# Kernel tuning notes

Hardware: AMD Instinct MI355X
Metric: run time of the kernel (lower is better)

The kernel has to match this reference:

```python
"""Two-layer hybrid streaming-encoder trunk with sandwich RMSNorm.

Layer 0 (even): one combined input projection feeds two parallel head groups:
  A) LFM2-style gated short convolution  y = B * conv3(C * h)  (1024 channels, 8 groups of 128)
  B) chunked attention over the own chunk + 8 previous chunks with a clipped
     relative-position bias per head (8 heads x 128)
  Outputs are concatenated and sent through one output projection.
Layer 1 (odd): one combined input projection feeds two parallel head groups:
  C) HGRN2 gated linear recurrence with state expansion and a per-layer lower
     bound on the forget gate (8 heads, expand 128, dv 128), chunkwise form
  D) GLA linear attention with a low-rank data-dependent decay
     (4 heads, dk 128, dv 256), chunkwise form
  Outputs are concatenated and sent through one output projection.
Every layer: h += RMSNorm_post(mixer(RMSNorm_pre(h))); h += RMSNorm_post(MLP(RMSNorm_pre(h)))
with a squared-ReLU MLP of hidden width 4*D_MODEL.

Input x: (BATCH, SEQ, D_MODEL) float32.  Output: (BATCH, SEQ, D_MODEL).
"""
import jax, jax.numpy as jnp
from jax import lax
import numpy as np

D_MODEL = 2048
BATCH = 4
SEQ = 4096
DEPTH = 2

CHUNK = 64
EPS = 1e-6
MIX_HALF = D_MODEL // 2

CONV_WIDTH = 3
CONV_DIM = MIX_HALF
ATT_HEADS = 8
ATT_HEAD_DIM = MIX_HALF // ATT_HEADS
ATT_PAST_CHUNKS = 8
ATT_BAND = (ATT_PAST_CHUNKS + 1) * CHUNK
REL_CLIP = 256
REL_TABLE = (CHUNK - 1) + REL_CLIP + 1

HGRN_HEADS = 8
HGRN_EXPAND = 128
HGRN_DK_TOTAL = HGRN_HEADS * HGRN_EXPAND
HGRN_DV_TOTAL = MIX_HALF
HGRN_DV = HGRN_DV_TOTAL // HGRN_HEADS
GLA_HEADS = 4
GLA_DV_TOTAL = MIX_HALF
GLA_DK_TOTAL = GLA_DV_TOTAL // 2
GLA_DK = GLA_DK_TOTAL // GLA_HEADS
GLA_DV = GLA_DV_TOTAL // GLA_HEADS
GLA_GATE_RANK = 16
GLA_GATE_NORMALIZER = 16.0

EVEN_SIZES = (CONV_DIM, CONV_DIM, CONV_DIM, MIX_HALF, MIX_HALF, MIX_HALF)
ODD_SIZES = (HGRN_DK_TOTAL, HGRN_DK_TOTAL, HGRN_DV_TOTAL, HGRN_DV_TOTAL,
             GLA_DK_TOTAL, GLA_DK_TOTAL, GLA_DV_TOTAL, GLA_DV_TOTAL, GLA_GATE_RANK)
EVEN_IN = 3 * CONV_DIM + 3 * MIX_HALF
ODD_IN = 2 * HGRN_DK_TOTAL + 2 * HGRN_DV_TOTAL + 2 * GLA_DK_TOTAL + 2 * GLA_DV_TOTAL + GLA_GATE_RANK
D_FF = 4 * D_MODEL
N_EVEN = (DEPTH + 1) // 2
N_ODD = DEPTH // 2


def rmsnorm(x, g):
    x32 = x.astype(jnp.float32)
    y = x32 * lax.rsqrt(jnp.mean(x32 * x32, axis=-1, keepdims=True) + EPS)
    return (y * g.astype(jnp.float32)).astype(x.dtype)


def split_cols(t, sizes):
    idx = [int(v) for v in np.cumsum(sizes)[:-1]]
    return jnp.split(t, idx, axis=-1)


def short_conv_mixer(b_gate, c_gate, h, conv_w):
    u = c_gate * h
    s = u.shape[1]
    up = jnp.pad(u, ((0, 0), (CONV_WIDTH - 1, 0), (0, 0)))
    y = conv_w[0] * up[:, 0:s]
    for j in range(1, CONV_WIDTH):
        y = y + conv_w[j] * up[:, j:j + s]
    return b_gate * y


def chunked_band_attention(q, k, v, rel_bias):
    b, s, h, dh = q.shape
    nc = s // CHUNK
    pad = ((0, 0), (ATT_PAST_CHUNKS * CHUNK, 0), (0, 0), (0, 0))
    kp = jnp.pad(k, pad).reshape(b, nc + ATT_PAST_CHUNKS, CHUNK, h, dh)
    vp = jnp.pad(v, pad).reshape(b, nc + ATT_PAST_CHUNKS, CHUNK, h, dh)
    k_band = jnp.concatenate([kp[:, j:j + nc] for j in range(ATT_PAST_CHUNKS + 1)], axis=2)
    v_band = jnp.concatenate([vp[:, j:j + nc] for j in range(ATT_PAST_CHUNKS + 1)], axis=2)
    qc = q.reshape(b, nc, CHUNK, h, dh)
    scores = jnp.einsum('bnqhd,bnkhd->bhnqk', qc, k_band).astype(jnp.float32) * (dh ** -0.5)
    qi = np.arange(CHUNK)[:, None]
    ki = np.arange(ATT_BAND)[None, :]
    rel = ATT_PAST_CHUNKS * CHUNK + qi - ki
    idx = np.clip(rel, -(CHUNK - 1), REL_CLIP) + (CHUNK - 1)
    bias = rel_bias[:, idx].astype(jnp.float32)
    valid = (np.arange(nc)[:, None] + ki // CHUNK) >= ATT_PAST_CHUNKS
    scores = scores + bias[None, :, None]
    scores = jnp.where(valid[None, None, :, None, :], scores, -1e30)
    p = jax.nn.softmax(scores, axis=-1).astype(v.dtype)
    o = jnp.einsum('bhnqk,bnkhd->bnqhd', p, v_band)
    return o.reshape(b, s, h * dh)


def chunk_gated_recurrence(q, k, v, log_a):
    out_dtype = v.dtype
    b, s, h, dk = q.shape
    dv = v.shape[-1]
    nc = s // CHUNK

    def to_chunks(t):
        return t.astype(jnp.float32).reshape(b, nc, CHUNK, h, t.shape[-1]).transpose(1, 0, 3, 2, 4)

    qc, kc, vc = to_chunks(q), to_chunks(k), to_chunks(v)
    bc = jnp.cumsum(to_chunks(log_a), axis=3)
    causal = np.tril(np.ones((CHUNK, CHUNK), dtype=bool))[:, :, None]

    def step(state, inp):
        q_, k_, v_, b_ = inp
        diff = b_[:, :, :, None, :] - b_[:, :, None, :, :]
        decay = jnp.exp(jnp.where(causal, diff, -jnp.inf))
        scores = jnp.einsum('bhtd,bhsd,bhtsd->bhts', q_, k_, decay)
        o = jnp.einsum('bhts,bhse->bhte', scores, v_) + jnp.einsum('bhtd,bhde->bhte', q_ * jnp.exp(b_), state)
        b_last = b_[:, :, -1:, :]
        state = jnp.exp(b_last[:, :, 0, :])[..., None] * state + jnp.einsum('bhsd,bhse->bhde', k_ * jnp.exp(b_last - b_), v_)
        return state, o

    s0 = jnp.zeros((b, h, dk, dv), jnp.float32)
    _, o = lax.scan(step, s0, (qc, kc, vc, bc))
    return o.transpose(1, 0, 3, 2, 4).reshape(b, s, h, dv).astype(out_dtype)


def hgrn2_mixer(q_raw, f_raw, i_raw, g_raw, lb, norm_g):
    b, s, _ = q_raw.shape
    q = jax.nn.silu(q_raw).reshape(b, s, HGRN_HEADS, HGRN_EXPAND)
    f = lb + (1.0 - lb) * jax.nn.sigmoid(f_raw.astype(jnp.float32))
    log_f = jnp.log(f).reshape(b, s, HGRN_HEADS, HGRN_EXPAND)
    k = (1.0 - f).reshape(b, s, HGRN_HEADS, HGRN_EXPAND)
    i = i_raw.reshape(b, s, HGRN_HEADS, HGRN_DV)
    o = chunk_gated_recurrence(q, k, i, log_f)
    o = rmsnorm(o, norm_g.reshape(HGRN_HEADS, HGRN_DV)).reshape(b, s, HGRN_DV_TOTAL)
    return o * jax.nn.silu(g_raw)


def gla_mixer(q_raw, k_raw, v_raw, r_raw, a_lr, wa2, ba, norm_g):
    b, s, _ = q_raw.shape
    q = q_raw.reshape(b, s, GLA_HEADS, GLA_DK) * (GLA_DK ** -0.5)
    k = k_raw.reshape(b, s, GLA_HEADS, GLA_DK)
    v = v_raw.reshape(b, s, GLA_HEADS, GLA_DV)
    log_a = jax.nn.log_sigmoid((a_lr @ wa2 + ba).astype(jnp.float32)) / GLA_GATE_NORMALIZER
    o = chunk_gated_recurrence(q, k, v, log_a.reshape(b, s, GLA_HEADS, GLA_DK))
    o = rmsnorm(o, norm_g.reshape(GLA_HEADS, GLA_DV)).reshape(b, s, GLA_DV_TOTAL)
    return o * jax.nn.silu(r_raw)


def setup_inputs(seed: int = 0) -> dict:
    key = jax.random.key(seed)
    ks = jax.random.split(key, 16)
    f32 = jnp.float32
    nrm = lambda k, shape, sc: jax.random.normal(k, shape, f32) * sc
    return {
        "x": nrm(ks[0], (BATCH, SEQ, D_MODEL), 1.0),
        "norm_g": 1.0 + nrm(ks[1], (DEPTH, 4, D_MODEL), 0.02),
        "even_w_in": nrm(ks[2], (N_EVEN, D_MODEL, EVEN_IN), D_MODEL ** -0.5),
        "even_conv_w": nrm(ks[3], (N_EVEN, CONV_WIDTH, CONV_DIM), CONV_WIDTH ** -0.5),
        "even_rel_bias": nrm(ks[4], (N_EVEN, ATT_HEADS, REL_TABLE), 0.1),
        "even_w_out": nrm(ks[5], (N_EVEN, D_MODEL, D_MODEL), D_MODEL ** -0.5),
        "odd_w_in": nrm(ks[6], (N_ODD, D_MODEL, ODD_IN), D_MODEL ** -0.5),
        "hgrn_lb": nrm(ks[7], (DEPTH, HGRN_DK_TOTAL), 0.5),
        "hgrn_norm_g": 1.0 + nrm(ks[8], (N_ODD, HGRN_DV_TOTAL), 0.02),
        "gla_wa2": nrm(ks[9], (N_ODD, GLA_GATE_RANK, GLA_DK_TOTAL), GLA_GATE_RANK ** -0.5),
        "gla_ba": nrm(ks[10], (N_ODD, GLA_DK_TOTAL), 0.01),
        "gla_norm_g": 1.0 + nrm(ks[11], (N_ODD, GLA_DV_TOTAL), 0.02),
        "odd_w_out": nrm(ks[12], (N_ODD, D_MODEL, D_MODEL), D_MODEL ** -0.5),
        "mlp_w1": nrm(ks[13], (DEPTH, D_MODEL, D_FF), D_MODEL ** -0.5),
        "mlp_w2": nrm(ks[14], (DEPTH, D_FF, D_MODEL), D_FF ** -0.5),
    }


def reference(x, norm_g, even_w_in, even_conv_w, even_rel_bias, even_w_out,
              odd_w_in, hgrn_lb, hgrn_norm_g, gla_wa2, gla_ba, gla_norm_g, odd_w_out,
              mlp_w1, mlp_w2):
    b, s, _ = x.shape
    lb_soft = jax.nn.softmax(hgrn_lb.astype(jnp.float32), axis=0)
    lb_all = jnp.cumsum(lb_soft, axis=0) - lb_soft[0]
    h = x
    for l in range(DEPTH):
        g = norm_g[l]
        u = rmsnorm(h, g[0])
        if l % 2 == 0:
            e = l // 2
            proj = u @ even_w_in[e]
            b_gate, c_gate, hc, q, k, v = split_cols(proj, EVEN_SIZES)
            ya = short_conv_mixer(b_gate, c_gate, hc, even_conv_w[e])
            shp = (b, s, ATT_HEADS, ATT_HEAD_DIM)
            yb = chunked_band_attention(q.reshape(shp), k.reshape(shp), v.reshape(shp), even_rel_bias[e])
            y = jnp.concatenate([ya, yb], axis=-1) @ even_w_out[e]
        else:
            o_i = l // 2
            proj = u @ odd_w_in[o_i]
            hq, hf, hi, hg, gq, gk, gv, gr, ga = split_cols(proj, ODD_SIZES)
            yc = hgrn2_mixer(hq, hf, hi, hg, lb_all[l], hgrn_norm_g[o_i])
            yd = gla_mixer(gq, gk, gv, gr, ga, gla_wa2[o_i], gla_ba[o_i], gla_norm_g[o_i])
            y = jnp.concatenate([yc, yd], axis=-1) @ odd_w_out[o_i]
        h = h + rmsnorm(y, g[1])
        u = rmsnorm(h, g[2])
        z = jnp.square(jax.nn.relu(u @ mlp_w1[l])) @ mlp_w2[l]
        h = h + rmsnorm(z, g[3])
    return h
```

## Files before the change

### kernel.hip

```cpp
#include <hip/hip_runtime.h>
#include <hip/hip_cooperative_groups.h>
#include <cstdio>
namespace cg = cooperative_groups;

#ifndef ONE_LAUNCH
#define ONE_LAUNCH 1
#endif

typedef unsigned short bf16_t;
typedef short bf16x8 __attribute__((ext_vector_type(8)));
typedef float f32x4 __attribute__((ext_vector_type(4)));
typedef unsigned u32x4 __attribute__((ext_vector_type(4)));
typedef unsigned u32x2 __attribute__((ext_vector_type(2)));
#define LAS __attribute__((address_space(3)))

constexpr int DM = 2048, NTOK = 16384, SEQ = 4096, DFF = 8192;
constexpr int LDE = 5120;
constexpr int LDO = 5376;
constexpr float EPS = 1e-6f;

constexpr size_t WS_WOUT = 0;
constexpr size_t WS_W1 = 8388608;
constexpr size_t WS_W2 = WS_W1 + 33554432;
constexpr size_t WS_U = WS_W2 + 33554432;
constexpr size_t WS_BIG = WS_U + 67108864;
constexpr size_t WS_WIN = WS_BIG + 268435456;
constexpr size_t WS_YZ = WS_WIN + 30408704;
constexpr size_t WS_VT_E = WS_BIG + (size_t)NTOK * LDE * 2;
constexpr size_t WS_VT_O = WS_BIG + (size_t)NTOK * LDO * 2;
constexpr size_t WS_ST = WS_VT_O + 67108864;
constexpr size_t WS_DEC = WS_ST + 134217728;
constexpr size_t WS_BAR = WS_DEC + 3072 * 128 * 4;
constexpr size_t WS_RS = WS_BAR + 16384;
constexpr size_t WS_END = WS_RS + 65536;

constexpr int LDS_BYTES = 131072 + 4096;

__device__ __forceinline__ float bf2f(bf16_t v) { return __uint_as_float(((unsigned)v) << 16); }
typedef float f32x2 __attribute__((ext_vector_type(2)));
typedef __bf16 bf16x2v __attribute__((ext_vector_type(2)));
__device__ __forceinline__ unsigned pk2(float lo, float hi) { f32x2 v = {lo, hi}; bf16x2v b = __builtin_convertvector(v, bf16x2v); return __builtin_bit_cast(unsigned, b); }
__device__ __forceinline__ bf16_t f2bf(float f) { return __builtin_bit_cast(bf16_t, (__bf16)f); }
__device__ __forceinline__ float wave_sum(float v) {
#pragma unroll
    for (int o = 1; o < 64; o <<= 1) v += __shfl_xor(v, o);
    return v;
}
__device__ __forceinline__ float frcp(float x) { return __builtin_amdgcn_rcpf(x); }
__device__ __forceinline__ float sigmoidf_(float x) { return frcp(1.f + __expf(-x)); }
#define LDS_WAIT() asm volatile("s_waitcnt lgkmcnt(0)" ::: "memory")
__device__ __forceinline__ float dpp_f(float v, int ctrl_sel) {
    const int x = __float_as_int(v); int y;
    if (ctrl_sel == 0) y = __builtin_amdgcn_update_dpp(x, x, 0xB1, 0xF, 0xF, false);
    else if (ctrl_sel == 1) y = __builtin_amdgcn_update_dpp(x, x, 0x4E, 0xF, 0xF, false);
    else if (ctrl_sel == 2) y = __builtin_amdgcn_update_dpp(x, x, 0x141, 0xF, 0xF, false);
    else y = __builtin_amdgcn_update_dpp(x, x, 0x140, 0xF, 0xF, false);
    return __int_as_float(y);
}
__device__ __forceinline__ float row16_max(float v) { v = fmaxf(v, dpp_f(v, 0)); v = fmaxf(v, dpp_f(v, 1)); v = fmaxf(v, dpp_f(v, 2)); v = fmaxf(v, dpp_f(v, 3)); return v; }
__device__ __forceinline__ float row16_sum(float v) { v += dpp_f(v, 0); v += dpp_f(v, 1); v += dpp_f(v, 2); v += dpp_f(v, 3); return v; }

namespace pg8 {
constexpr int BM = 256, BK = 64, HALF = 128, HTB = HALF * BK * 2, STAGE_BYTES = 8 * HTB, NXCD = 8, WGM = 8;
__host__ __device__ __forceinline__ int lds_byte(int r, int c) { const int st = (r >> 4) * 2 + (c >> 5), rr = r & 15, cc = c & 31, ob = rr * 64 + cc * 2; return st * 1024 + (ob ^ (((ob >> 9) & 1) << 5)); }
__host__ __device__ __forceinline__ void stage_rc(int b, int& R, int& C) { const int st = b / 1024, sb = b % 1024, swz = sb ^ (((sb >> 9) & 1) << 5); R = (st >> 1) * 16 + swz / 64; C = (st & 1) * 32 + (swz % 64) / 2; }
__host__ __device__ __forceinline__ int perm32(int rho) { const int n = rho >> 4, i = rho & 15; return 8 * (i >> 2) + 4 * n + (i & 3); }
struct Unit { int pm, pn; };
struct Gemm { const bf16_t* A; const bf16_t* Bt; int M, N, K; };
struct StaticOrder {
    int nM, nN, nwg, G, c;
    __device__ void init(int M, int N, int G_, int c_) { nM = M / BM; nN = N / BM; nwg = nM * nN; G = G_; c = c_; }
    __device__ bool next(int i, Unit& u) const {
        const long L = (long)i * G + c; if (L >= nwg) return false;
        int wgid = (int)L; { const int q = nwg / NXCD, r = nwg % NXCD, xcd = wgid % NXCD, off = wgid / NXCD; wgid = (xcd < r ? xcd * (q + 1) : r * (q + 1) + (xcd - r) * q) + off; }
        const int nig = WGM * nN, gid = wgid / nig, fm = gid * WGM, gsz = (nM - fm) < WGM ? (nM - fm) : WGM;
        u.pm = fm + ((wgid % nig) % gsz); u.pn = (wgid % nig) / gsz; return true;
    }
};
template <int ACT, int RS> struct EpiB {
    static constexpr bool PERM = true;
    bf16_t* O; int ldc; const float* rs;
    __device__ __forceinline__ void load_rs(const Unit& u, int wr, int fr, float (&rsv)[8]) const {
        if (RS == 1) {
#pragma unroll
            for (int q = 0; q < 8; ++q) rsv[q] = rs[u.pm * BM + wr * 64 + fr + (q >> 2) * HALF + (q & 3) * 16]; }
    }
    __device__ __forceinline__ void operator()(const f32x4 (&acc)[2][2][4][2], const Unit& u, int wr, int wc, int fr, int fq, const float (&rsv)[8]) const {
        const int row0 = u.pm * BM + wr * 64 + fr, col0 = u.pn * BM + wc * 32 + 8 * fq;
        f32x4 cs[2][2];
        if (RS == 2) {
#pragma unroll
            for (int bj = 0; bj < 2; ++bj) { cs[bj][0] = *(const f32x4*)(rs + col0 + bj * HALF); cs[bj][1] = *(const f32x4*)(rs + col0 + bj * HALF + 4); } }
#pragma unroll
        for (int ai = 0; ai < 2; ++ai)
#pragma unroll
            for (int m = 0; m < 4; ++m) { const int row = row0 + ai * HALF + m * 16; bf16_t* rowp = O + (size_t)row * ldc + col0;
                float rsc = 1.f; if (RS == 1) rsc = rsv[ai * 4 + m];
#pragma unroll
                for (int bj = 0; bj < 2; ++bj) { f32x4 v0 = acc[ai][bj][m][0], v1 = acc[ai][bj][m][1];
                    if (RS == 1) { v0 *= rsc; v1 *= rsc; }
                    if (RS == 2) { v0 *= cs[bj][0]; v1 *= cs[bj][1]; }
                    if (ACT == 1) {
#pragma unroll
                        for (int j = 0; j < 4; ++j) { float a = fmaxf(v0[j], 0.f), b = fmaxf(v1[j], 0.f); v0[j] = a * a; v1[j] = b * b; } }
                    u32x4 w; w.x = pk2(v0[0], v0[1]); w.y = pk2(v0[2], v0[3]); w.z = pk2(v1[0], v1[1]); w.w = pk2(v1[2], v1[3]);
                    *(u32x4*)(rowp + bj * HALF) = w; } }
    }
};

template <class Epi, class Sched>
__device__ __forceinline__ void gemm_phase(LAS unsigned char* lds, const Gemm g, const Sched& S, const Epi& E) {
    const int tid = threadIdx.x, wid = __builtin_amdgcn_readfirstlane(tid >> 6), lane = tid & 63, wr = wid >> 2, wc = wid & 3, fr = lane & 15, fq = lane >> 4;
    const int K = g.K, nt = K / BK;
    unsigned voffA[2], voffB[2];
#pragma unroll
    for (int i = 0; i < 2; ++i) { int R, C; stage_rc(tid * 16 + i * 8192, R, C); const int Rb = Epi::PERM ? ((R & ~31) + perm32(R & 31)) : R;
        voffA[i] = (unsigned)(R * K + C) * 2u; voffB[i] = (unsigned)(Rb * K + C) * 2u; }
    const size_t kstep = (size_t)(BK * 2);
    const size_t hstep = (size_t)HALF * K * 2;
    const size_t tstep = 2 * hstep;
    const unsigned ldsw = (unsigned)wid * 1024u;
    const int aoff = lds_byte(wr * 64 + fr, fq * 8), boff = lds_byte(wc * 32 + fr, fq * 8);
#define PG8_SA(b, h) (((b) * 2 + (h)) * HTB)
#define PG8_SB(b, h) ((4 + (b) * 2 + (h)) * HTB)
#define PG8_STAGE(bufoff, gbase, voff) do { _Pragma("unroll") for (int _i = 0; _i < 2; ++_i) \
        __builtin_amdgcn_global_load_lds((const unsigned*)((const char*)(gbase) + (voff)[_i]), (LAS unsigned*)(lds + (bufoff) + ldsw + _i * 8192), 16, 0, 0); } while (0)
#define PG8_LDA(dst, b, h) do { _Pragma("unroll") for (int m = 0; m < 4; ++m) _Pragma("unroll") for (int k = 0; k < 2; ++k) dst[m][k] = *(const LAS bf16x8*)(lds + PG8_SA(b, h) + aoff + m * 2048 + k * 1024); } while (0)
#define PG8_LDB(dst, b, h) do { _Pragma("unroll") for (int n = 0; n < 2; ++n) _Pragma("unroll") for (int k = 0; k < 2; ++k) dst[n][k] = *(const LAS bf16x8*)(lds + PG8_SB(b, h) + boff + n * 2048 + k * 1024); } while (0)
#define PG8_MMA(ai, bj, At, Bt) do { __builtin_amdgcn_s_setprio(1); _Pragma("unroll") for (int m = 0; m < 4; ++m) _Pragma("unroll") for (int n = 0; n < 2; ++n) _Pragma("unroll") for (int k = 0; k < 2; ++k) \
        acc[ai][bj][m][n] = __builtin_amdgcn_mfma_f32_16x16x32_bf16(Bt[n][k], At[m][k], acc[ai][bj][m][n], 0, 0, 0); __builtin_amdgcn_s_setprio(0); } while (0)
#define PG8_WAIT_V(n) asm volatile("s_waitcnt vmcnt(" #n ")" ::: "memory")
#define PG8_WAIT_L(n) asm volatile("s_waitcnt lgkmcnt(" #n ")" ::: "memory")
#define PG8_BAR __builtin_amdgcn_s_barrier()
#define PG8_SCHED __builtin_amdgcn_sched_barrier(0)
    Unit cur, nxt; int ui = 0;
    if (!S.next(0, cur)) return;
    f32x4 acc[2][2][4][2];
#pragma unroll
    for (int a = 0; a < 2; ++a)
#pragma unroll
        for (int b = 0; b < 2; ++b)
#pragma unroll
            for (int m = 0; m < 4; ++m)
#pragma unroll
                for (int n = 0; n < 2; ++n) acc[a][b][m][n] = (f32x4){0.f, 0.f, 0.f, 0.f};
    bf16x8 At[4][2], B0[2][2], B1[2][2];
    const char* cA = (const char*)g.A + (size_t)cur.pm * tstep; const char* cB = (const char*)g.Bt + (size_t)cur.pn * tstep;
    float rsv[8] = {1.f, 1.f, 1.f, 1.f, 1.f, 1.f, 1.f, 1.f};
    E.load_rs(cur, wr, fr, rsv);
    PG8_STAGE(PG8_SB(0, 0), cB, voffB); PG8_STAGE(PG8_SB(0, 1), cB + hstep, voffB); PG8_STAGE(PG8_SA(0, 0), cA, voffA); PG8_STAGE(PG8_SA(0, 1), cA + hstep, voffA);
    if (wr == 1) PG8_BAR;
    PG8_WAIT_V(2); PG8_BAR;
    PG8_STAGE(PG8_SB(1, 0), cB + kstep, voffB); PG8_STAGE(PG8_SA(1, 0), cA + kstep, voffA); PG8_STAGE(PG8_SB(1, 1), cB + hstep + kstep, voffB);
    PG8_WAIT_V(6); PG8_BAR;
    for (;;) {
        const bool has_next = S.next(ui + 1, nxt);
        const char* nA = has_next ? (const char*)g.A + (size_t)nxt.pm * tstep : cA; const char* nB = has_next ? (const char*)g.Bt + (size_t)nxt.pn * tstep : cB;
        for (int t = 0; t < nt; t += 2) {
            const bool last = (t == nt - 2);
            const char* a1 = cA + (size_t)(t + 1) * kstep;
            const char* a2 = last ? nA : cA + (size_t)(t + 2) * kstep; const char* b2 = last ? nB : cB + (size_t)(t + 2) * kstep;
            const char* a3 = a2 + kstep; const char* b3 = b2 + kstep;
            PG8_LDB(B0, 0, 0); PG8_LDB(B1, 0, 1); PG8_SCHED; PG8_LDA(At, 0, 0); PG8_STAGE(PG8_SA(1, 1), a1 + hstep, voffA);
            PG8_WAIT_V(8); PG8_WAIT_L(0); PG8_BAR; PG8_MMA(0, 0, At, B0); PG8_MMA(0, 1, At, B1); PG8_BAR; PG8_SCHED;
            PG8_LDA(At, 0, 1); PG8_STAGE(PG8_SB(0, 0), b2, voffB); PG8_STAGE(PG8_SB(0, 1), b2 + hstep, voffB); PG8_STAGE(PG8_SA(0, 0), a2, voffA);
            PG8_WAIT_V(8); PG8_WAIT_L(0); PG8_BAR; PG8_MMA(1, 0, At, B0); PG8_MMA(1, 1, At, B1); PG8_BAR; PG8_SCHED;
            PG8_LDB(B0, 1, 0); PG8_LDB(B1, 1, 1); PG8_SCHED; PG8_LDA(At, 1, 0); PG8_STAGE(PG8_SA(0, 1), a2 + hstep, voffA);
            PG8_WAIT_V(8); PG8_WAIT_L(0); PG8_BAR; PG8_MMA(0, 0, At, B0); PG8_MMA(0, 1, At, B1); PG8_BAR; PG8_SCHED;
            PG8_LDA(At, 1, 1); PG8_STAGE(PG8_SB(1, 0), b3, voffB); PG8_STAGE(PG8_SB(1, 1), b3 + hstep, voffB); PG8_STAGE(PG8_SA(1, 0), a3, voffA);
            PG8_WAIT_V(8); PG8_WAIT_L(0); PG8_BAR; PG8_MMA(1, 0, At, B0); PG8_MMA(1, 1, At, B1); PG8_BAR; PG8_SCHED;
        }
        if (wr == 0) PG8_BAR;
        E(acc, cur, wr, wc, fr, fq, rsv);
        if (!has_next) break;
        E.load_rs(nxt, wr, fr, rsv);
#pragma unroll
        for (int a = 0; a < 2; ++a)
#pragma unroll
            for (int b = 0; b < 2; ++b)
#pragma unroll
                for (int m = 0; m < 4; ++m)
#pragma unroll
                    for (int n = 0; n < 2; ++n) acc[a][b][m][n] = (f32x4){0.f, 0.f, 0.f, 0.f};
        cur = nxt; cA = nA; cB = nB; ++ui;
        if (wr == 1) PG8_BAR;
    }
    PG8_WAIT_V(0);
    PG8_BAR;
#undef PG8_SA
#undef PG8_SB
#undef PG8_STAGE
#undef PG8_LDA
#undef PG8_LDB
#undef PG8_MMA
#undef PG8_WAIT_V
#undef PG8_WAIT_L
#undef PG8_BAR
#undef PG8_SCHED
}
}

struct Params {
    const float* x; const float* norm_g; const float* even_w_in; const float* conv_w; const float* rel_bias; const float* even_w_out;
    const float* odd_w_in; const float* hgrn_lb; const float* hgrn_ng; const float* wa2; const float* ba; const float* gla_ng; const float* odd_w_out;
    const float* w1; const float* w2; float* out; unsigned char* ws; int ph_lo, ph_hi;
};

__device__ __forceinline__ void cvt_seg(const float* __restrict__ W, int K, int NS, int c0, int nc, bf16_t* __restrict__ WT, int r0, const float* __restrict__ gf, float* scr, int gw, int NGW, int lane) {
    const int nblk = (nc + 31) >> 5, nitems = (K >> 6) * nblk;
    const int krow = lane >> 3, c4 = (lane & 7) * 4;
    for (int it = gw; it < nitems; it += NGW) {
        const int kb = it / nblk, nb = it - kb * nblk, k0 = kb * 64, n0 = nb * 32;
        const bool ok = (n0 + c4) < nc;
        const float* src = W + (size_t)(k0 + krow) * NS + c0 + n0 + c4;
        f32x4 v[8];
#pragma unroll
        for (int i = 0; i < 8; ++i) v[i] = ok ? *(const f32x4*)(src + (size_t)(8 * i) * NS) : (f32x4){0.f, 0.f, 0.f, 0.f};
        if (gf) {
#pragma unroll
            for (int i = 0; i < 8; ++i) v[i] *= gf[k0 + 8 * i + krow]; }
#pragma unroll
        for (int i = 0; i < 8; ++i) { float* d = scr + (8 * i + krow) * 33 + c4; d[0] = v[i][0]; d[1] = v[i][1]; d[2] = v[i][2]; d[3] = v[i][3]; }
        LDS_WAIT();
        const int c = lane & 7;
#pragma unroll
        for (int j = 0; j < 4; ++j) { const int n = (lane >> 3) + 8 * j; const float* s = scr + (8 * c) * 33 + n;
            u32x4 o; o.x = pk2(s[0], s[33]); o.y = pk2(s[66], s[99]); o.z = pk2(s[132], s[165]); o.w = pk2(s[198], s[231]);
            if (n0 + n < nc) *(u32x4*)(WT + (size_t)(r0 + n0 + n) * K + k0 + 8 * c) = o; }
        LDS_WAIT();
    }
}

template <int MODE>
__device__ __forceinline__ void rowwise(const float* __restrict__ xin, const bf16_t* __restrict__ ysrc, const float* __restrict__ g1,
                                        bf16_t* hb, float* __restrict__ rsout, float* __restrict__ out, int gw, int NGW, int lane) {
    for (int row0 = gw; row0 < NTOK; row0 += 2 * NGW) {
        f32x4 h[2][4][2]; u32x4 yw[2][4], hw[2][4];
#pragma unroll
        for (int rr = 0; rr < 2; ++rr) { const size_t rb = (size_t)(row0 + rr * NGW) * DM;
#pragma unroll
            for (int j = 0; j < 4; ++j) { const int col = 512 * j + 8 * lane;
                if (MODE == 0) { h[rr][j][0] = *(const f32x4*)(xin + rb + col); h[rr][j][1] = *(const f32x4*)(xin + rb + col + 4); }
                else { hw[rr][j] = *(const u32x4*)(hb + rb + col); yw[rr][j] = *(const u32x4*)(ysrc + rb + col); } } }
#pragma unroll
        for (int rr = 0; rr < 2; ++rr) {
            const int row = row0 + rr * NGW; const size_t rb = (size_t)row * DM;
            if (MODE != 0) {
                float y[4][8]; float ss = 0.f;
#pragma unroll
                for (int j = 0; j < 4; ++j) {
#pragma unroll
                    for (int e = 0; e < 4; ++e) { y[j][2 * e] = __uint_as_float(yw[rr][j][e] << 16); y[j][2 * e + 1] = __uint_as_float(yw[rr][j][e] & 0xffff0000u);
                        h[rr][j][e >> 1][(2 * e) & 3] = __uint_as_float(hw[rr][j][e] << 16); h[rr][j][e >> 1][(2 * e + 1) & 3] = __uint_as_float(hw[rr][j][e] & 0xffff0000u); }
#pragma unroll
                    for (int e = 0; e < 8; ++e) ss += y[j][e] * y[j][e]; }
                const float rs = rsqrtf(wave_sum(ss) * (1.f / DM) + EPS);
#pragma unroll
                for (int j = 0; j < 4; ++j) { const int col = 512 * j + 8 * lane; const f32x4 ga = *(const f32x4*)(g1 + col), gb = *(const f32x4*)(g1 + col + 4);
#pragma unroll
                    for (int e = 0; e < 4; ++e) { h[rr][j][0][e] += y[j][e] * rs * ga[e]; h[rr][j][1][e] += y[j][4 + e] * rs * gb[e]; }
                    if (MODE == 2) { *(f32x4*)(out + rb + col) = h[rr][j][0]; *(f32x4*)(out + rb + col + 4) = h[rr][j][1]; } }
            }
            if (MODE != 2) {
                float ss = 0.f;
#pragma unroll
                for (int j = 0; j < 4; ++j)
#pragma unroll
                    for (int e = 0; e < 4; ++e) ss += h[rr][j][0][e] * h[rr][j][0][e] + h[rr][j][1][e] * h[rr][j][1][e];
                const float rs = rsqrtf(wave_sum(ss) * (1.f / DM) + EPS);
                if (lane == 0) rsout[row] = rs;
#pragma unroll
                for (int j = 0; j < 4; ++j) { const int col = 512 * j + 8 * lane;
                    u32x4 o; o.x = pk2(h[rr][j][0][0], h[rr][j][0][1]); o.y = pk2(h[rr][j][0][2], h[rr][j][0][3]);
                    o.z = pk2(h[rr][j][1][0], h[rr][j][1][1]); o.w = pk2(h[rr][j][1][2], h[rr][j][1][3]);
                    *(u32x4*)(hb + rb + col) = o; }
            }
        }
    }
}

__device__ __forceinline__ void conv_phase(const bf16_t* __restrict__ P, const float* __restrict__ cw, bf16_t* __restrict__ ycat) {
    const int nthr = gridDim.x * 512;
#pragma unroll 2
    for (int it = blockIdx.x * 512 + threadIdx.x; it < NTOK * 128; it += nthr) {
        const int t = it >> 7, c0 = (it & 127) * 8, tp = t & (SEQ - 1);
        const bf16_t* row = P + (size_t)t * LDE + c0;
        const u32x4 bg = *(const u32x4*)(row), c2 = *(const u32x4*)(row + 1024), h2 = *(const u32x4*)(row + 2048);
        u32x4 c1 = (u32x4){0, 0, 0, 0}, h1 = c1, cz = c1, hz = c1;
        if (tp >= 1) { c1 = *(const u32x4*)(row - LDE + 1024); h1 = *(const u32x4*)(row - LDE + 2048); }
        if (tp >= 2) { cz = *(const u32x4*)(row - 2 * LDE + 1024); hz = *(const u32x4*)(row - 2 * LDE + 2048); }
        float o[8];
#pragma unroll
        for (int e = 0; e < 8; ++e) {
            const int sh = (e & 1) ? 0 : 16; const int w = e >> 1;
            auto get = [&](const u32x4& v) { return __uint_as_float((v[w] << sh) & 0xffff0000u); };
            const float u2 = get(c2) * get(h2), u1 = get(c1) * get(h1), u0 = get(cz) * get(hz);
            const float y = cw[c0 + e] * u0 + cw[1024 + c0 + e] * u1 + cw[2048 + c0 + e] * u2;
            o[e] = get(bg) * y;
        }
        u32x4 w; w.x = pk2(o[0], o[1]); w.y = pk2(o[2], o[3]); w.z = pk2(o[4], o[5]); w.w = pk2(o[6], o[7]);
        *(u32x4*)(ycat + (size_t)t * DM + c0) = w;
    }
}

__device__ __forceinline__ void attn_phase(unsigned char* smem, const bf16_t* __restrict__ P, const bf16_t* __restrict__ VT, const float* __restrict__ relb, bf16_t* __restrict__ ycat) {
    const int tid = threadIdx.x, lane = tid & 63, wave = tid >> 6, half = wave >> 2, w4 = wave & 3, ltid = tid & 255, r = lane & 15, q8 = lane >> 4;
    unsigned char* base = smem + half * 47616;
    bf16_t* kS = (bf16_t*)base;
    bf16_t* vS = (bf16_t*)(base + 17408);
    bf16_t* pS = (bf16_t*)(base + 35840);
    float* bS = (float*)(base + 45056);
    const float scale = 0.08838834764831845f * 1.4426950408889634f;
    for (int pair = blockIdx.x; pair < 1024; pair += gridDim.x) {
        const int hp = pair & 3, n = (pair >> 2) & 63, b = pair >> 8, head = hp * 2 + half;
        const int tok0 = b * SEQ + n * 64;
        __syncthreads();
        for (int i = ltid; i < 640; i += 256) bS[i] = relb[head * 320 + (i < 319 ? i : 319)] * 1.4426950408889634f;
        bf16x8 qf[4];
        { const bf16_t* qp = P + (size_t)(tok0 + 16 * w4 + r) * LDE + 3072 + head * 128 + 8 * q8;
#pragma unroll
          for (int kk = 0; kk < 4; ++kk) qf[kk] = *(const bf16x8*)(qp + 32 * kk); }
        float m[4], l[4]; f32x4 o[8];
#pragma unroll
        for (int j = 0; j < 4; ++j) { m[j] = -1e30f; l[j] = 0.f; }
#pragma unroll
        for (int i = 0; i < 8; ++i) o[i] = (f32x4){0.f, 0.f, 0.f, 0.f};
        const int js0 = (n < 8 ? 8 - n : 0);
        u32x4 kA[4], vA[4], kB[4], vB[4];
#define ATT_LOAD(KR, VR, JS) do { const int _kt = tok0 + ((JS) - 8) * 64; _Pragma("unroll") for (int i = 0; i < 4; ++i) { const int ch = ltid + 256 * i; \
            KR[i] = *(const u32x4*)(P + (size_t)(_kt + (ch >> 4)) * LDE + 4096 + head * 128 + (ch & 15) * 8); \
            VR[i] = *(const u32x4*)(VT + (size_t)(head * 128 + (ch >> 3)) * NTOK + _kt + (ch & 7) * 8); } } while (0)
        ATT_LOAD(kA, vA, js0);
        if (js0 < 8) ATT_LOAD(kB, vB, js0 + 1);
        auto tile = [&](u32x4 (&KR)[4], u32x4 (&VR)[4], const int js) {
            __syncthreads();
#pragma unroll
            for (int i = 0; i < 4; ++i) { const int ch = ltid + 256 * i;
                *(u32x4*)(kS + (ch >> 4) * 136 + (ch & 15) * 8) = KR[i];
                *(u32x4*)(vS + (ch >> 3) * 72 + (ch & 7) * 8) = VR[i]; }
            __syncthreads();
            if (js + 2 <= 8) ATT_LOAD(KR, VR, js + 2);
            f32x4 s[4];
#pragma unroll
            for (int nt = 0; nt < 4; ++nt) { s[nt] = (f32x4){0.f, 0.f, 0.f, 0.f};
#pragma unroll
                for (int kk = 0; kk < 4; ++kk) { const bf16x8 kf = *(const bf16x8*)(kS + (16 * nt + r) * 136 + 32 * kk + 8 * q8);
                    s[nt] = __builtin_amdgcn_mfma_f32_16x16x32_bf16(qf[kk], kf, s[nt], 0, 0, 0); } }
            float alpha[4];
            const float* bT = bS + (16 * w4 + 4 * q8 - r + 63 + (8 - js) * 64);
#pragma unroll
            for (int j = 0; j < 4; ++j) {
                float mx = -1e30f;
#pragma unroll
                for (int nt = 0; nt < 4; ++nt) { const float v = s[nt][j] * scale + bT[j - 16 * nt]; s[nt][j] = v; mx = fmaxf(mx, v); }
                mx = row16_max(mx);
                const float mn = fmaxf(m[j], mx); alpha[j] = __builtin_amdgcn_exp2f(m[j] - mn); m[j] = mn;
                float ps = 0.f;
#pragma unroll
                for (int nt = 0; nt < 4; ++nt) { const float pp = __builtin_amdgcn_exp2f(s[nt][j] - mn); ps += pp; pS[(16 * w4 + 4 * q8 + j) * 72 + 16 * nt + r] = f2bf(pp); }
                l[j] = l[j] * alpha[j] + ps;
            }
#pragma unroll
            for (int i = 0; i < 8; ++i)
#pragma unroll
                for (int j = 0; j < 4; ++j) o[i][j] *= alpha[j];
            LDS_WAIT();
#pragma unroll
            for (int kk = 0; kk < 2; ++kk) { const bf16x8 pf = *(const bf16x8*)(pS + (16 * w4 + r) * 72 + 32 * kk + 8 * q8);
#pragma unroll
                for (int i = 0; i < 8; ++i) { const bf16x8 vf = *(const bf16x8*)(vS + (16 * i + r) * 72 + 32 * kk + 8 * q8);
                    o[i] = __builtin_amdgcn_mfma_f32_16x16x32_bf16(pf, vf, o[i], 0, 0, 0); } }
        };
        for (int js = js0; js <= 8; js += 2) { tile(kA, vA, js); if (js + 1 <= 8) tile(kB, vB, js + 1); }
#pragma unroll
        for (int j = 0; j < 4; ++j) { float lt = l[j];
#pragma unroll
            for (int ofs = 1; ofs < 16; ofs <<= 1) lt += __shfl_xor(lt, ofs);
            const float inv = frcp(lt);
            bf16_t* op = ycat + (size_t)(tok0 + 16 * w4 + 4 * q8 + j) * DM + 1024 + head * 128 + r;
#pragma unroll
            for (int i = 0; i < 8; ++i) op[16 * i] = f2bf(o[i][j] * inv); }
    }
}

template <int KIND, bool WANT_Q>
__device__ __forceinline__ void decay_qk(const Params& p, const bf16_t* __restrict__ P, int tok0, int hd, int d, int tq, float (&bl)[16], float (&kv)[16], float (&qv)[16]) {
    const int col = hd * 128 + d;
    const bf16_t* rp = P + (size_t)(tok0 + 16 * tq) * LDO;
    if (KIND == 0) {
        const float lb = frcp(1.f + __expf(p.hgrn_lb[col] - p.hgrn_lb[1024 + col]));
        float run = 0.f;
#pragma unroll
        for (int jj = 0; jj < 16; ++jj) {
            const float fr = bf2f(rp[(size_t)jj * LDO + 1024 + col]);
            const float f = lb + (1.f - lb) * sigmoidf_(fr);
            run += __logf(f); bl[jj] = run; kv[jj] = 1.f - f;
            if (WANT_Q) { const float qr = bf2f(rp[(size_t)jj * LDO + col]); qv[jj] = qr * sigmoidf_(qr); }
        }
    } else {
        float w[16];
#pragma unroll
        for (int rr = 0; rr < 16; ++rr) w[rr] = p.wa2[rr * 512 + col];
        const float bias = p.ba[col];
        float run = 0.f;
#pragma unroll
        for (int jj = 0; jj < 16; ++jj) {
            const u32x4 g0 = *(const u32x4*)(rp + (size_t)jj * LDO + 5120), g1 = *(const u32x4*)(rp + (size_t)jj * LDO + 5128);
            float xx = bias;
#pragma unroll
            for (int e = 0; e < 4; ++e) {
                xx += __uint_as_float(g0[e] << 16) * w[2 * e] + __uint_as_float(g0[e] & 0xffff0000u) * w[2 * e + 1];
                xx += __uint_as_float(g1[e] << 16) * w[8 + 2 * e] + __uint_as_float(g1[e] & 0xffff0000u) * w[8 + 2 * e + 1];
            }
            const float ls = fminf(xx, 0.f) - __logf(1.f + __expf(-fabsf(xx)));
            run += ls * (1.f / 16.f); bl[jj] = run;
            kv[jj] = bf2f(rp[(size_t)jj * LDO + 3584 + col]);
            if (WANT_Q) qv[jj] = bf2f(rp[(size_t)jj * LDO + 3072 + col]) * 0.08838834764831845f;
        }
    }
}

template <int KIND>
__device__ __forceinline__ void passA_item(const Params& p, unsigned char* smem_base, const bf16_t* __restrict__ P, const bf16_t* __restrict__ VT, bf16_t* __restrict__ ST, float* __restrict__ DEC, int idx, int par) {
    unsigned char* smem = smem_base + par * 57344;
    constexpr int DV = KIND ? 256 : 128;
    const int tid = threadIdx.x, lane = tid & 63, wave = tid >> 6, r = lane & 15, q8 = lane >> 4, d = tid & 127, tq = tid >> 7;
    const int c = idx & 63, bh = idx >> 6, hd = KIND ? (bh & 3) : (bh & 7), b = KIND ? (bh >> 2) : (bh >> 3);
    const int tok0 = b * SEQ + c * 64;
    bf16_t* kT = (bf16_t*)smem;
    bf16_t* vS = (bf16_t*)(smem + 18432);
    float* tot = (float*)(smem + 18432 + 36864);
    float bl[16], kv[16], qv[16];
    u32x4 vr[DV / 64];
    { const bf16_t* vsrc = VT + (size_t)((KIND ? 1024 + hd * 256 : hd * 128)) * NTOK + tok0;
#pragma unroll
      for (int i = 0; i < DV / 64; ++i) { const int ch = tid + 512 * i, row = ch >> 3, c8 = ch & 7; vr[i] = *(const u32x4*)(vsrc + (size_t)row * NTOK + c8 * 8); } }
    decay_qk<KIND, false>(p, P, tok0, hd, d, tq, bl, kv, qv);
    tot[tq * 128 + d] = bl[15];
#pragma unroll
    for (int i = 0; i < DV / 64; ++i) { const int ch = tid + 512 * i, row = ch >> 3, c8 = ch & 7; *(u32x4*)(vS + row * 72 + c8 * 8) = vr[i]; }
    __syncthreads();
    const float t0 = tot[d], t1 = tot[128 + d], t2 = tot[256 + d], t3 = tot[384 + d];
    const float r4 = t0 + t1 + t2 + t3;
    const float rpre = (tq > 0 ? t0 : 0.f) + (tq > 1 ? t1 : 0.f) + (tq > 2 ? t2 : 0.f);
    {
        float kt[16];
#pragma unroll
        for (int jj = 0; jj < 16; ++jj) kt[jj] = kv[jj] * __expf(r4 - rpre - bl[jj]);
        u32x4 w0, w1;
        w0.x = pk2(kt[0], kt[1]); w0.y = pk2(kt[2], kt[3]); w0.z = pk2(kt[4], kt[5]); w0.w = pk2(kt[6], kt[7]);
        w1.x = pk2(kt[8], kt[9]); w1.y = pk2(kt[10], kt[11]); w1.z = pk2(kt[12], kt[13]); w1.w = pk2(kt[14], kt[15]);
        *(u32x4*)(kT + d * 72 + 16 * tq) = w0; *(u32x4*)(kT + d * 72 + 16 * tq + 8) = w1;
    }
    const int gitem = (KIND ? 2048 : 0) + idx;
    if (tq == 0) DEC[(size_t)gitem * 128 + d] = __expf(r4);
    __syncthreads();
    const int d0 = 16 * wave;
    bf16x8 af[2];
#pragma unroll
    for (int kk = 0; kk < 2; ++kk) af[kk] = *(const bf16x8*)(kT + (d0 + r) * 72 + 32 * kk + 8 * q8);
    bf16_t* stb = ST + (KIND ? (size_t)33554432 : 0) + (size_t)idx * (DV * 128);
#pragma unroll
    for (int nt = 0; nt < DV / 16; ++nt) {
        f32x4 acc = (f32x4){0.f, 0.f, 0.f, 0.f};
#pragma unroll
        for (int kk = 0; kk < 2; ++kk) { const bf16x8 bfr = *(const bf16x8*)(vS + (16 * nt + r) * 72 + 32 * kk + 8 * q8);
            acc = __builtin_amdgcn_mfma_f32_16x16x32_bf16(af[kk], bfr, acc, 0, 0, 0); }
        u32x2 w; w.x = pk2(acc[0], acc[1]); w.y = pk2(acc[2], acc[3]);
        *(u32x2*)(stb + (size_t)(16 * nt + r) * 128 + d0 + 4 * q8) = w;
    }
}

__device__ __forceinline__ void scan_phase(bf16_t* __restrict__ ST, const float* __restrict__ DEC) {
    const int nthr = gridDim.x * 512;
    for (int gid = blockIdx.x * 512 + threadIdx.x; gid < 131072; gid += nthr) {
        const int kind = gid >> 16, v = gid & 65535;
        const int vper = kind ? 4096 : 2048, bh = v / vper, vi = v - bh * vper, d0 = (vi * 8) & 127;
        const size_t csz = kind ? 32768 : 16384;
        bf16_t* sp = ST + (kind ? (size_t)33554432 : 0) + (size_t)bh * 64 * csz + (size_t)vi * 8;
        const float* dp = DEC + (size_t)((kind ? 2048 : 0) + bh * 64) * 128 + d0;
        float S[8];
#pragma unroll
        for (int e = 0; e < 8; ++e) S[e] = 0.f;
#pragma unroll 8
        for (int c = 0; c < 64; ++c) {
            const u32x4 u = *(const u32x4*)(sp + (size_t)c * csz);
            const f32x4 da = *(const f32x4*)(dp + c * 128), db = *(const f32x4*)(dp + c * 128 + 4);
            u32x4 w; w.x = pk2(S[0], S[1]); w.y = pk2(S[2], S[3]); w.z = pk2(S[4], S[5]); w.w = pk2(S[6], S[7]);
            *(u32x4*)(sp + (size_t)c * csz) = w;
#pragma unroll
            for (int e = 0; e < 4; ++e) {
                S[2 * e] = S[2 * e] * (e < 2 ? da[2 * e] : db[2 * e - 4]) + __uint_as_float(u[e] << 16);
                S[2 * e + 1] = S[2 * e + 1] * (e < 2 ? da[2 * e + 1] : db[2 * e - 3]) + __uint_as_float(u[e] & 0xffff0000u);
            }
        }
    }
}

template <int KIND>
__device__ __forceinline__ void passC_item(const Params& p, unsigned char* smem, const bf16_t* __restrict__ P, const bf16_t* __restrict__ VT, const bf16_t* __restrict__ ST, bf16_t* __restrict__ ycat, int idx) {
    constexpr int DV = KIND ? 256 : 128;
    const int tid = threadIdx.x, lane = tid & 63, wave = tid >> 6, r = lane & 15, q8 = lane >> 4, d = tid & 127, tq = tid >> 7;
    const int c = idx & 63, bh = idx >> 6, hd = KIND ? (bh & 3) : (bh & 7), b = KIND ? (bh >> 2) : (bh >> 3);
    const int tok0 = b * SEQ + c * 64;
    bf16_t* qs = (bf16_t*)smem;
    bf16_t* qh = (bf16_t*)(smem + 17408);
    bf16_t* ks = (bf16_t*)(smem + 34816);
    bf16_t* vS = (bf16_t*)(smem + 78336);
    bf16_t* pS = (bf16_t*)(smem + 115200);
    float* tot = (float*)(smem + 124416);
    float* ssq = (float*)(smem + 126464);
    float bl[16], kv[16], qv[16];
    u32x4 vr[DV / 64];
    { const bf16_t* vsrc = VT + (size_t)((KIND ? 1024 + hd * 256 : hd * 128)) * NTOK + tok0;
#pragma unroll
      for (int i = 0; i < DV / 64; ++i) { const int ch = tid + 512 * i, row = ch >> 3, c8 = ch & 7; vr[i] = *(const u32x4*)(vsrc + (size_t)row * NTOK + c8 * 8); } }
    decay_qk<KIND, true>(p, P, tok0, hd, d, tq, bl, kv, qv);
    tot[tq * 128 + d] = bl[15];
#pragma unroll
    for (int i = 0; i < DV / 64; ++i) { const int ch = tid + 512 * i, row = ch >> 3, c8 = ch & 7; *(u32x4*)(vS + row * 72 + c8 * 8) = vr[i]; }
    for (int i = tid; i < 64 * 72 / 8; i += 512) *(u32x4*)(pS + i * 8) = (u32x4){0, 0, 0, 0};
    __syncthreads();
    constexpr int NT = DV / 32;
    constexpr int NPRE = 4;
    const int oi = wave & 3, oeh = wave >> 2;
    const bf16_t* stb = ST + (KIND ? (size_t)33554432 : 0) + (size_t)idx * (DV * 128);
    const int gcol = KIND ? 4096 + hd * 256 : 2048 + hd * 128;
    bf16x8 bst[NPRE][4];
#pragma unroll
    for (int nt = 0; nt < NPRE; ++nt)
#pragma unroll
        for (int kk = 0; kk < 4; ++kk) bst[nt][kk] = *(const bf16x8*)(stb + (size_t)(oeh * (DV / 2) + 16 * nt + r) * 128 + 32 * kk + 8 * q8);
    bf16_t graw[4][NT];
#pragma unroll
    for (int j = 0; j < 4; ++j)
#pragma unroll
        for (int nt = 0; nt < NT; ++nt) graw[j][nt] = P[(size_t)(tok0 + 16 * oi + 4 * q8 + j) * LDO + gcol + oeh * (DV / 2) + 16 * nt + r];
    {
        const float t0 = tot[d], t1 = tot[128 + d], t2 = tot[256 + d];
        const float rpre = (tq > 0 ? t0 : 0.f) + (tq > 1 ? t1 : 0.f) + (tq > 2 ? t2 : 0.f);
        const float Ttq = bl[15], rn = rpre + Ttq;
        const float einv = __expf(fminf(-Ttq, 80.f));
        const float f1 = (tq == 1) ? einv : __expf(fminf(t0 - rn, 0.f));
        const float f2 = (tq == 2) ? einv : __expf(fminf(t0 + t1 - rn, 0.f));
        const float f3 = (tq == 3) ? einv : __expf(fminf(t0 + t1 + t2 - rn, 0.f));
        const float erp = __expf(rpre);
#pragma unroll
        for (int jj = 0; jj < 16; ++jj) {
            const int t = 16 * tq + jj;
            const float ql = qv[jj] * __expf(bl[jj]);
            qs[t * 136 + d] = f2bf(ql);
            qh[t * 136 + d] = f2bf(ql * erp);
            const float kb = kv[jj] * __expf(Ttq - bl[jj]);
            if (tq == 0) ks[(0 + t) * 136 + d] = f2bf(kb * einv);
            if (tq <= 1) ks[(16 + t) * 136 + d] = f2bf(kb * f1);
            if (tq <= 2) ks[(48 + t) * 136 + d] = f2bf(kb * f2);
            ks[(96 + t) * 136 + d] = f2bf(kb * f3);
        }
    }
    __syncthreads();
    {
        const int i = wave >> 1, off = 8 * i * (i + 1);
        bf16x8 af[4];
#pragma unroll
        for (int kk = 0; kk < 4; ++kk) af[kk] = *(const bf16x8*)(qs + (16 * i + r) * 136 + 32 * kk + 8 * q8);
        for (int jt = (wave & 1); jt <= i; jt += 2) {
            f32x4 acc = (f32x4){0.f, 0.f, 0.f, 0.f};
#pragma unroll
            for (int kk = 0; kk < 4; ++kk) { const bf16x8 bfr = *(const bf16x8*)(ks + (off + 16 * jt + r) * 136 + 32 * kk + 8 * q8);
                acc = __builtin_amdgcn_mfma_f32_16x16x32_bf16(af[kk], bfr, acc, 0, 0, 0); }
#pragma unroll
            for (int j = 0; j < 4; ++j) { float v = acc[j]; if (jt == i && r > 4 * q8 + j) v = 0.f;
                pS[(16 * i + 4 * q8 + j) * 72 + 16 * jt + r] = f2bf(v); }
        }
    }
    __syncthreads();
    {
        const int i = oi, eh = oeh;
        bf16x8 ap[2], aq[4];
#pragma unroll
        for (int kk = 0; kk < 2; ++kk) ap[kk] = *(const bf16x8*)(pS + (16 * i + r) * 72 + 32 * kk + 8 * q8);
#pragma unroll
        for (int kk = 0; kk < 4; ++kk) aq[kk] = *(const bf16x8*)(qh + (16 * i + r) * 136 + 32 * kk + 8 * q8);
        f32x4 o[NT];
        float ss[4] = {0.f, 0.f, 0.f, 0.f};
#pragma unroll
        for (int nt = 0; nt < NT; ++nt) {
            const int e0 = eh * (DV / 2) + 16 * nt;
            f32x4 acc = (f32x4){0.f, 0.f, 0.f, 0.f};
#pragma unroll
            for (int kk = 0; kk < 2; ++kk) { const bf16x8 bfr = *(const bf16x8*)(vS + (e0 + r) * 72 + 32 * kk + 8 * q8);
                acc = __builtin_amdgcn_mfma_f32_16x16x32_bf16(ap[kk], bfr, acc, 0, 0, 0); }
#pragma unroll
            for (int kk = 0; kk < 4; ++kk) { bf16x8 bfr;
                if (nt < NPRE) bfr = bst[nt < NPRE ? nt : 0][kk]; else bfr = *(const bf16x8*)(stb + (size_t)(e0 + r) * 128 + 32 * kk + 8 * q8);
                acc = __builtin_amdgcn_mfma_f32_16x16x32_bf16(aq[kk], bfr, acc, 0, 0, 0); }
            o[nt] = acc;
#pragma unroll
            for (int j = 0; j < 4; ++j) ss[j] += acc[j] * acc[j];
        }
#pragma unroll
        for (int j = 0; j < 4; ++j) {
#pragma unroll
            for (int ofs = 1; ofs < 16; ofs <<= 1) ss[j] += __shfl_xor(ss[j], ofs);
            if (r == 0) ssq[eh * 64 + 16 * i + 4 * q8 + j] = ss[j];
        }
        __syncthreads();
        const float* ng = (KIND ? p.gla_ng + hd * 256 : p.hgrn_ng + hd * 128);
        const int ycol = KIND ? 1024 + hd * 256 : hd * 128;
#pragma unroll
        for (int j = 0; j < 4; ++j) {
            const int t = 16 * i + 4 * q8 + j;
            const float rstd = __builtin_amdgcn_rsqf((ssq[t] + ssq[64 + t]) * (1.f / DV) + EPS);
            bf16_t* yp = ycat + (size_t)(tok0 + t) * DM + ycol;
#pragma unroll
            for (int nt = 0; nt < NT; ++nt) { const int e = eh * (DV / 2) + 16 * nt + r;
                const float g = bf2f(graw[j][nt]);
                yp[e] = f2bf(o[nt][j] * rstd * ng[e] * (g * sigmoidf_(g))); }
        }
    }
}

#define XB_TMO      128
#define XB_XCNT(j)  (256  + 64 * (j))
#define XB_XSUB(j)  (1280 + 64 * (j))
#define XB_XGEN(j)  (2304 + 64 * (j))
#define XB_TOP      3328
#define XB_TOPGEN   3392
#define XCD_BAR_WORDS 3456
#define XB_SPIN_CAP (1u << 18)
__device__ __forceinline__ unsigned xb_ld(unsigned* p)              { return __hip_atomic_load(p, __ATOMIC_RELAXED, __HIP_MEMORY_SCOPE_AGENT); }
__device__ __forceinline__ unsigned xb_add(unsigned* p, unsigned v) { return __hip_atomic_fetch_add(p, v, __ATOMIC_RELAXED, __HIP_MEMORY_SCOPE_AGENT); }
__device__ __forceinline__ unsigned xb_xcc_id() { return (unsigned)__builtin_amdgcn_s_getreg((3 << 11) | 20) & 0xFu; }
#define XB_SPIN(cond, bar) do { unsigned _sp = 0; while (cond) { __builtin_amdgcn_s_sleep(1); \
    if ((++_sp & 255u) == 0u) { if (xb_ld(&(bar)[XB_TMO])) break; if (_sp > XB_SPIN_CAP) { atomicAdd(&(bar)[XB_TMO], 1u); break; } } } } while (0)
struct XcdBarrier { unsigned* bar; unsigned x; volatile LAS unsigned* st; };
__device__ __forceinline__ XcdBarrier xcd_barrier_post(unsigned* bar, volatile LAS unsigned* st) {
    XcdBarrier b; b.bar = bar; b.x = xb_xcc_id(); b.st = st;
    if (threadIdx.x == 0) (void)xb_add(&bar[XB_XCNT(b.x)], 1u);
    return b;
}
__device__ __forceinline__ void xcd_barrier_complete(unsigned* bar, unsigned x, unsigned& nloc, unsigned& nx) {
    const unsigned G = gridDim.x * gridDim.y * gridDim.z;
    unsigned sum, cnt, mine, sp = 0u;
    for (;;) {
        sum = 0u; cnt = 0u; mine = 0u;
#pragma unroll
        for (unsigned j = 0; j < 16; ++j) { const unsigned c = xb_ld(&bar[XB_XCNT(j)]); sum += c; cnt += (c > 0u) ? 1u : 0u; mine = (j == x) ? c : mine; }
        if (sum == G) break;
        __builtin_amdgcn_s_sleep(1);
        if ((++sp & 255u) == 0u) { if (xb_ld(&bar[XB_TMO])) break; if (sp > XB_SPIN_CAP) { atomicAdd(&bar[XB_TMO], 1u); break; } }
    }
    nloc = mine > 0u ? mine : 1u; nx = cnt > 0u ? cnt : 1u;
}
__device__ __forceinline__ void xcd_barrier(const XcdBarrier& b) {
    asm volatile("s_waitcnt vmcnt(0)" ::: "memory");
    __syncthreads();
    if (threadIdx.x == 0) {
        unsigned* bar = b.bar;
        __builtin_amdgcn_s_waitcnt(0);
        unsigned nloc = b.st[0], nx = b.st[1];
        if (nloc == 0u) { xcd_barrier_complete(bar, b.x, nloc, nx); b.st[0] = nloc; b.st[1] = nx; }
        const unsigned old = xb_add(&bar[XB_XSUB(b.x)], 1u);
        const unsigned gen = old / nloc;
        if (old + 1u == (gen + 1u) * nloc) {
            __builtin_amdgcn_fence(__ATOMIC_RELEASE, "agent");
            asm volatile("s_waitcnt vmcnt(0)" ::: "memory");
            const unsigned og = xb_add(&bar[XB_TOP], 1u);
            const unsigned tg = og / nx;
            if (og + 1u == (tg + 1u) * nx) xb_add(&bar[XB_TOPGEN], 1u);
            else XB_SPIN(xb_ld(&bar[XB_TOPGEN]) == tg, bar);
            __builtin_amdgcn_fence(__ATOMIC_ACQUIRE, "agent");
            xb_add(&bar[XB_XGEN(b.x)], 1u);
            asm volatile("s_waitcnt vmcnt(0)" ::: "memory");
        } else {
            XB_SPIN(xb_ld(&bar[XB_XGEN(b.x)]) == gen, bar);
// ... 144 lines not shown
```

Before: 3.549 ms.

## Add lazy softmax rescaling and constant-bias fast path to band attention

The chunked band attention loop now rescales the running max and output accumulators only when some row's max grows by more than 8 (log2 units), decided per wavefront with __any. Tiles far enough in the past that the relative bias is clipped use one constant bias value instead of per-element table reads. The two-tile double-buffered register prefetch is replaced by a single prefetch buffer with a plain loop, which frees registers but leaves less load-ahead distance. Lazy rescaling lets exp2 values reach up to 2^8 before normalisation, which is safe in fp32 but bounds precision in the bf16 probabilities.

```diff
diff --git a/kernel.hip b/kernel.hip
--- a/kernel.hip
+++ b/kernel.hip
@@ -326,52 +326,67 @@
 #pragma unroll
         for (int i = 0; i < 8; ++i) o[i] = (f32x4){0.f, 0.f, 0.f, 0.f};
         const int js0 = (n < 8 ? 8 - n : 0);
-        u32x4 kA[4], vA[4], kB[4], vB[4];
-#define ATT_LOAD(KR, VR, JS) do { const int _kt = tok0 + ((JS) - 8) * 64; _Pragma("unroll") for (int i = 0; i < 4; ++i) { const int ch = ltid + 256 * i; \
-            KR[i] = *(const u32x4*)(P + (size_t)(_kt + (ch >> 4)) * LDE + 4096 + head * 128 + (ch & 15) * 8); \
-            VR[i] = *(const u32x4*)(VT + (size_t)(head * 128 + (ch >> 3)) * NTOK + _kt + (ch & 7) * 8); } } while (0)
-        ATT_LOAD(kA, vA, js0);
-        if (js0 < 8) ATT_LOAD(kB, vB, js0 + 1);
-        auto tile = [&](u32x4 (&KR)[4], u32x4 (&VR)[4], const int js) {
+        u32x4 kreg[4], vreg[4];
+        { const int ktok0 = tok0 + (js0 - 8) * 64;
+#pragma unroll
+          for (int i = 0; i < 4; ++i) { const int ch = ltid + 256 * i;
+              kreg[i] = *(const u32x4*)(P + (size_t)(ktok0 + (ch >> 4)) * LDE + 4096 + head * 128 + (ch & 15) * 8);
+              vreg[i] = *(const u32x4*)(VT + (size_t)(head * 128 + (ch >> 3)) * NTOK + ktok0 + (ch & 7) * 8); } }
+        for (int js = js0; js <= 8; ++js) {
             __syncthreads();
 #pragma unroll
             for (int i = 0; i < 4; ++i) { const int ch = ltid + 256 * i;
-                *(u32x4*)(kS + (ch >> 4) * 136 + (ch & 15) * 8) = KR[i];
-                *(u32x4*)(vS + (ch >> 3) * 72 + (ch & 7) * 8) = VR[i]; }
+                *(u32x4*)(kS + (ch >> 4) * 136 + (ch & 15) * 8) = kreg[i];
+                *(u32x4*)(vS + (ch >> 3) * 72 + (ch & 7) * 8) = vreg[i]; }
             __syncthreads();
-            if (js + 2 <= 8) ATT_LOAD(KR, VR, js + 2);
+            if (js < 8) { const int ktok0 = tok0 + (js + 1 - 8) * 64;
+#pragma unroll
+                for (int i = 0; i < 4; ++i) { const int ch = ltid + 256 * i;
+                    kreg[i] = *(const u32x4*)(P + (size_t)(ktok0 + (ch >> 4)) * LDE + 4096 + head * 128 + (ch & 15) * 8);
+                    vreg[i] = *(const u32x4*)(VT + (size_t)(head * 128 + (ch >> 3)) * NTOK + ktok0 + (ch & 7) * 8); } }
             f32x4 s[4];
 #pragma unroll
             for (int nt = 0; nt < 4; ++nt) { s[nt] = (f32x4){0.f, 0.f, 0.f, 0.f};
 #pragma unroll
                 for (int kk = 0; kk < 4; ++kk) { const bf16x8 kf = *(const bf16x8*)(kS + (16 * nt + r) * 136 + 32 * kk + 8 * q8);
                     s[nt] = __builtin_amdgcn_mfma_f32_16x16x32_bf16(qf[kk], kf, s[nt], 0, 0, 0); } }
-            float alpha[4];
             const float* bT = bS + (16 * w4 + 4 * q8 - r + 63 + (8 - js) * 64);
-#pragma unroll
-            for (int j = 0; j < 4; ++j) {
-                float mx = -1e30f;
-#pragma unroll
-                for (int nt = 0; nt < 4; ++nt) { const float v = s[nt][j] * scale + bT[j - 16 * nt]; s[nt][j] = v; mx = fmaxf(mx, v); }
-                mx = row16_max(mx);
-                const float mn = fmaxf(m[j], mx); alpha[j] = __builtin_amdgcn_exp2f(m[j] - mn); m[j] = mn;
-                float ps = 0.f;
-#pragma unroll
-                for (int nt = 0; nt < 4; ++nt) { const float pp = __builtin_amdgcn_exp2f(s[nt][j] - mn); ps += pp; pS[(16 * w4 + 4 * q8 + j) * 72 + 16 * nt + r] = f2bf(pp); }
-                l[j] = l[j] * alpha[j] + ps;
+            float mx[4];
+            if (js <= 3) {
+                const float cb = bS[639];
+#pragma unroll
+                for (int j = 0; j < 4; ++j) { float t = -1e30f;
+#pragma unroll
+                    for (int nt = 0; nt < 4; ++nt) { const float v = s[nt][j] * scale + cb; s[nt][j] = v; t = fmaxf(t, v); }
+                    mx[j] = row16_max(t); }
+            } else {
+#pragma unroll
+                for (int j = 0; j < 4; ++j) { float t = -1e30f;
+#pragma unroll
+                    for (int nt = 0; nt < 4; ++nt) { const float v = s[nt][j] * scale + bT[j - 16 * nt]; s[nt][j] = v; t = fmaxf(t, v); }
+                    mx[j] = row16_max(t); }
             }
-#pragma unroll
-            for (int i = 0; i < 8; ++i)
-#pragma unroll
-                for (int j = 0; j < 4; ++j) o[i][j] *= alpha[j];
+            bool grow = false;
+#pragma unroll
+            for (int j = 0; j < 4; ++j) grow = grow || (mx[j] > m[j] + 8.f);
+            if (__any(grow)) {
+#pragma unroll
+                for (int j = 0; j < 4; ++j) { const float mn = fmaxf(m[j], mx[j]); const float al = __builtin_amdgcn_exp2f(m[j] - mn); m[j] = mn; l[j] *= al;
+#pragma unroll
+                    for (int i = 0; i < 8; ++i) o[i][j] *= al; }
+            }
+#pragma unroll
+            for (int j = 0; j < 4; ++j) { float ps = 0.f;
+#pragma unroll
+                for (int nt = 0; nt < 4; ++nt) { const float pp = __builtin_amdgcn_exp2f(s[nt][j] - m[j]); ps += pp; pS[(16 * w4 + 4 * q8 + j) * 72 + 16 * nt + r] = f2bf(pp); }
+                l[j] += ps; }
             LDS_WAIT();
 #pragma unroll
             for (int kk = 0; kk < 2; ++kk) { const bf16x8 pf = *(const bf16x8*)(pS + (16 * w4 + r) * 72 + 32 * kk + 8 * q8);
 #pragma unroll
                 for (int i = 0; i < 8; ++i) { const bf16x8 vf = *(const bf16x8*)(vS + (16 * i + r) * 72 + 32 * kk + 8 * q8);
                     o[i] = __builtin_amdgcn_mfma_f32_16x16x32_bf16(pf, vf, o[i], 0, 0, 0); } }
-        };
-        for (int js = js0; js <= 8; js += 2) { tile(kA, vA, js); if (js + 1 <= 8) tile(kB, vB, js + 1); }
+        }
 #pragma unroll
         for (int j = 0; j < 4; ++j) { float lt = l[j];
 #pragma unroll
```

After: 3.539 ms. Within noise of the previous version (-0.3%).
